# Performance work log

Measured on AMD Instinct MI355X. Metric: run time of the kernel, lower is better.

Reference implementation:

```python
"""Hybrid decoder layer with parallel head groups (Hymba-style).

Per layer (pre-RMSNorm residual sub-layers):
  1. parallel token mixer: one combined input projection whose columns are split into
     (a) dilated sliding-window attention (LongNet mixture of dilations): 3 dilation groups x 4
         query heads sharing 4 key/value heads, QK-norm, partial rotary; each group's branch
         gathers keys by stride and the three branches are merged per position by their
         softmax denominators -> 4 heads x 128;
     (b) multi-scale causal pooling mixer (PoolFormer style): 4 channel groups, trailing mean over
         2/4/8/16 positions minus the token, per-group linear map, per-channel scale -> 512;
     outputs concatenated -> one output projection.
  2. cross-attention (4 heads, QK-norm, no positions) into 256 memory tokens.
  3. dense SwiGLU FFN.
Inputs: x (BATCH, SEQ, D_MODEL) f32, mem (BATCH, 256, D_MODEL) f32, positions (BATCH, SEQ) int32,
plus per-layer weights stacked over DEPTH. Output: (BATCH, SEQ, D_MODEL).
"""
import jax, jax.numpy as jnp
from jax import lax

D_MODEL = 1024
BATCH = 2
SEQ = 8192
DEPTH = 1

HEAD_DIM = 128
ATT_HEADS = 4
DILATED_PAIRS = ((128, 1), (512, 4), (2048, 16))
N_DIL_GROUPS = len(DILATED_PAIRS)
Q_W = N_DIL_GROUPS * ATT_HEADS * HEAD_DIM
KV_W = ATT_HEADS * HEAD_DIM
POOL_WINDOWS = (2, 4, 8, 16)
N_POOL_GROUPS = len(POOL_WINDOWS)
POOL_GROUP_DIM = 128
POOL_W = N_POOL_GROUPS * POOL_GROUP_DIM
MIX_W = KV_W + POOL_W
IN_W = Q_W + 2 * KV_W + POOL_W
BLOCK = 128
ROT_DIM = HEAD_DIM // 4
ROT_HALF = ROT_DIM // 2
ROPE_THETA = 500000.0
N_MEM = 256
X_HEADS = 4
X_W = X_HEADS * HEAD_DIM
D_FF = ((8 * D_MODEL // 3 + 255) // 256) * 256
EPS = 1e-6
NEG_INF = -1e30


def rms_norm(x, g):
    xf = x.astype(jnp.float32)
    y = xf * lax.rsqrt(jnp.mean(xf * xf, axis=-1, keepdims=True) + EPS)
    return (y * g.astype(jnp.float32)).astype(x.dtype)


def rope_partial(t, cos, sin):
    ex = tuple(range(2, t.ndim - 1))
    c = jnp.expand_dims(cos, ex)
    s = jnp.expand_dims(sin, ex)
    tr = t[..., :ROT_DIM].astype(jnp.float32)
    x1, x2 = tr[..., :ROT_HALF], tr[..., ROT_HALF:]
    rot = jnp.concatenate([x1 * c - x2 * s, x2 * c + x1 * s], axis=-1).astype(t.dtype)
    return jnp.concatenate([rot, t[..., ROT_DIM:]], axis=-1)


def dilated_branch(q, k, v, window, dilation):
    """Causal dilated window attention. q,k,v (B,S,H,D), q pre-scaled.
    Query t attends to t - j*dilation for j = 0..window//dilation (keys gathered by stride:
    positions sharing t mod dilation form a subsequence, banded over 128-query blocks).
    Returns unnormalised accumulator (B,S,H,D), running max (B,S,H), denominator (B,S,H)."""
    B, S, H, D = q.shape
    n_back = window // dilation
    L = S // dilation
    nb = -(-L // BLOCK)
    Lp = nb * BLOCK

    def to_sub(t):
        t = t.astype(jnp.float32).reshape(B, L, dilation, H, D).transpose(0, 2, 3, 1, 4)
        return jnp.pad(t, ((0, 0), (0, 0), (0, 0), (0, Lp - L), (0, 0)))

    def windows(t):
        tp = jnp.pad(t, ((0, 0), (0, 0), (0, 0), (BLOCK, 0), (0, 0)))
        tp = tp.reshape(B, dilation, H, nb + 1, BLOCK, D)
        return jnp.concatenate([tp[:, :, :, :-1], tp[:, :, :, 1:]], axis=4)

    qb = to_sub(q).reshape(B, dilation, H, nb, BLOCK, D)
    kw = windows(to_sub(k))
    vw = windows(to_sub(v))
    s = jnp.einsum('bdhnqc,bdhnkc->bdhnqk', qb, kw)
    qi = jnp.arange(BLOCK)[:, None]
    kj = jnp.arange(2 * BLOCK)[None, :]
    delta = qi + BLOCK - kj
    key_idx = jnp.arange(nb)[:, None, None] * BLOCK - BLOCK + kj[None]
    valid = (delta >= 0) & (delta <= n_back) & (key_idx >= 0)
    s = jnp.where(valid, s, NEG_INF)
    m = jnp.max(s, axis=-1)
    p = jnp.exp(s - m[..., None])
    l = jnp.sum(p, axis=-1)
    acc = jnp.einsum('bdhnqk,bdhnkc->bdhnqc', p, vw)
    acc = acc.reshape(B, dilation, H, Lp, D)[:, :, :, :L].transpose(0, 3, 1, 2, 4).reshape(B, S, H, D)
    m = m.reshape(B, dilation, H, Lp)[..., :L].transpose(0, 3, 1, 2).reshape(B, S, H)
    l = l.reshape(B, dilation, H, Lp)[..., :L].transpose(0, 3, 1, 2).reshape(B, S, H)
    return acc, m, l


def pool_mixer(u, pool_w, pool_scale):
    """u (B,S,POOL_W): per channel group, causal trailing mean over w positions minus token,
    then per-group linear map and per-channel scale."""
    B, S, _ = u.shape
    uf = u.astype(jnp.float32).reshape(B, S, N_POOL_GROUPS, POOL_GROUP_DIM)
    c = jnp.cumsum(uf, axis=1)
    t = jnp.arange(S)
    outs = []
    for g, w in enumerate(POOL_WINDOWS):
        cg = c[:, :, g]
        shifted = jnp.pad(cg, ((0, 0), (w, 0), (0, 0)))[:, :S]
        count = jnp.minimum(t + 1, w).astype(jnp.float32)[None, :, None]
        outs.append((cg - shifted) / count - uf[:, :, g])
    d = jnp.stack(outs, axis=2).astype(u.dtype)
    y = jnp.einsum('bsgc,gce->bsge', d, pool_w).reshape(B, S, POOL_W)
    return y * pool_scale


def parallel_mixer(xn, cos, sin, w_in, q_norm_g, k_norm_g, pool_w, pool_scale, w_out):
    B, S, _ = xn.shape
    proj = xn @ w_in
    q, k, v, u = jnp.split(proj, [Q_W, Q_W + KV_W, Q_W + 2 * KV_W], axis=-1)
    q = q.reshape(B, S, N_DIL_GROUPS, ATT_HEADS, HEAD_DIM)
    k = k.reshape(B, S, ATT_HEADS, HEAD_DIM)
    v = v.reshape(B, S, ATT_HEADS, HEAD_DIM)
    q = rope_partial(rms_norm(q, q_norm_g), cos, sin) * (HEAD_DIM ** -0.5)
    k = rope_partial(rms_norm(k, k_norm_g), cos, sin)
    accs, ms, ls = [], [], []
    for g, (window, dilation) in enumerate(DILATED_PAIRS):
        a, m, l = dilated_branch(q[:, :, g], k, v, window, dilation)
        accs.append(a); ms.append(m); ls.append(l)
    ms = jnp.stack(ms)
    wts = jnp.exp(ms - jnp.max(ms, axis=0, keepdims=True))
    num = jnp.sum(wts[..., None] * jnp.stack(accs), axis=0)
    den = jnp.sum(wts * jnp.stack(ls), axis=0)
    attn = (num / den[..., None]).astype(xn.dtype).reshape(B, S, KV_W)
    pooled = pool_mixer(u, pool_w, pool_scale)
    return jnp.concatenate([attn, pooled], axis=-1) @ w_out


def memory_cross_attention(hn, mem_n, w_cq, w_ckv, cq_norm_g, ck_norm_g, w_co):
    B, S, _ = hn.shape
    M = mem_n.shape[1]
    q = (hn @ w_cq).reshape(B, S, X_HEADS, HEAD_DIM)
    k, v = jnp.split(mem_n @ w_ckv, 2, axis=-1)
    k = k.reshape(B, M, X_HEADS, HEAD_DIM)
    v = v.reshape(B, M, X_HEADS, HEAD_DIM)
    q = rms_norm(q, cq_norm_g).astype(jnp.float32) * (HEAD_DIM ** -0.5)
    k = rms_norm(k, ck_norm_g).astype(jnp.float32)
    p = jax.nn.softmax(jnp.einsum('bshd,bmhd->bhsm', q, k), axis=-1)
    o = jnp.einsum('bhsm,bmhd->bshd', p, v.astype(jnp.float32)).astype(hn.dtype)
    return o.reshape(B, S, X_W) @ w_co


def swiglu_ffn(hn, w_gate_up, w_down):
    g, u = jnp.split(hn @ w_gate_up, 2, axis=-1)
    return (jax.nn.silu(g) * u) @ w_down


def setup_inputs(seed: int = 0) -> dict:
    key = jax.random.key(seed)
    ks = jax.random.split(key, 24)
    f32 = jnp.float32

    def w(k, shape, fan_in):
        return jax.random.normal(k, shape, f32) * (fan_in ** -0.5)

    def gain(k, shape):
        return 1.0 + 0.02 * jax.random.normal(k, shape, f32)

    x = jax.random.normal(ks[0], (BATCH, SEQ, D_MODEL), f32)
    mem = jax.random.normal(ks[1], (BATCH, N_MEM, D_MODEL), f32)
    offset = jax.random.randint(ks[2], (BATCH, 1), 0, 4096, dtype=jnp.int32)
    positions = jnp.arange(SEQ, dtype=jnp.int32)[None, :] + offset
    return {
        "x": x,
        "mem": mem,
        "positions": positions,
        "mix_norm_g": gain(ks[3], (DEPTH, D_MODEL)),
        "w_in": w(ks[4], (DEPTH, D_MODEL, IN_W), D_MODEL),
        "q_norm_g": gain(ks[5], (DEPTH, HEAD_DIM)),
        "k_norm_g": gain(ks[6], (DEPTH, HEAD_DIM)),
        "pool_w": w(ks[7], (DEPTH, N_POOL_GROUPS, POOL_GROUP_DIM, POOL_GROUP_DIM), POOL_GROUP_DIM),
        "pool_scale": gain(ks[8], (DEPTH, POOL_W)),
        "w_out": w(ks[9], (DEPTH, MIX_W, D_MODEL), MIX_W),
        "cross_norm_g": gain(ks[10], (DEPTH, D_MODEL)),
        "mem_norm_g": gain(ks[11], (DEPTH, D_MODEL)),
        "w_cq": w(ks[12], (DEPTH, D_MODEL, X_W), D_MODEL),
        "w_ckv": w(ks[13], (DEPTH, D_MODEL, 2 * X_W), D_MODEL),
        "cq_norm_g": gain(ks[14], (DEPTH, HEAD_DIM)),
        "ck_norm_g": gain(ks[15], (DEPTH, HEAD_DIM)),
        "w_co": w(ks[16], (DEPTH, X_W, D_MODEL), X_W),
        "ffn_norm_g": gain(ks[17], (DEPTH, D_MODEL)),
        "w_gate_up": w(ks[18], (DEPTH, D_MODEL, 2 * D_FF), D_MODEL),
        "w_down": w(ks[19], (DEPTH, D_FF, D_MODEL), D_FF),
    }


def reference(x, mem, positions, mix_norm_g, w_in, q_norm_g, k_norm_g, pool_w, pool_scale, w_out,
              cross_norm_g, mem_norm_g, w_cq, w_ckv, cq_norm_g, ck_norm_g, w_co,
              ffn_norm_g, w_gate_up, w_down):
    inv_freq = ROPE_THETA ** (-jnp.arange(0, ROT_DIM, 2, dtype=jnp.float32) / ROT_DIM)
    ang = positions.astype(jnp.float32)[..., None] * inv_freq
    cos, sin = jnp.cos(ang), jnp.sin(ang)
    h = x
    for layer in range(DEPTH):
        h = h + parallel_mixer(rms_norm(h, mix_norm_g[layer]), cos, sin, w_in[layer],
                               q_norm_g[layer], k_norm_g[layer], pool_w[layer],
                               pool_scale[layer], w_out[layer])
        h = h + memory_cross_attention(rms_norm(h, cross_norm_g[layer]),
                                       rms_norm(mem, mem_norm_g[layer]), w_cq[layer],
                                       w_ckv[layer], cq_norm_g[layer], ck_norm_g[layer],
                                       w_co[layer])
        h = h + swiglu_ffn(rms_norm(h, ffn_norm_g[layer]), w_gate_up[layer], w_down[layer])
    return h
```

## Files before the change

kernel.hip:

```cpp
#include <hip/hip_runtime.h>
#include <hip/hip_cooperative_groups.h>
#include <cstdio>
#include <cstdint>
#include <cmath>
namespace cg = cooperative_groups;
namespace pg8 {
#define PG8_LAS __attribute__((address_space(3)))
typedef unsigned short bf16_t;
typedef short bf16x8 __attribute__((ext_vector_type(8)));
typedef float f32x4 __attribute__((ext_vector_type(4)));
typedef unsigned u32x4 __attribute__((ext_vector_type(4)));
constexpr int BM = 256, BK = 64, HALF = 128, HTB = HALF * BK * 2  , STAGE_BYTES = 8 * HTB, NXCD = 8, WGM = 8;

__host__ __device__ __forceinline__ int lds_byte(int r, int c) { const int st = (r >> 4) * 2 + (c >> 5), rr = r & 15, cc = c & 31, ob = rr * 64 + cc * 2; return st * 1024 + (ob ^ (((ob >> 9) & 1) << 5)); }
__host__ __device__ __forceinline__ void stage_rc(int b, int& R, int& C) { const int st = b / 1024, sb = b % 1024, swz = sb ^ (((sb >> 9) & 1) << 5); R = (st >> 1) * 16 + swz / 64; C = (st & 1) * 32 + (swz % 64) / 2; }
__host__ __device__ __forceinline__ int perm32(int rho) { const int n = rho >> 4, i = rho & 15; return 8 * (i >> 2) + 4 * n + (i & 3); }

struct Unit { int pm, pn; };
struct Gemm { const bf16_t* A; const bf16_t* Bt; int M, N, K; };

struct StaticOrder {
    int nM, nN, nwg, G, c;
    __host__ __device__ void init(int M, int N, int G_, int c_) { nM = M / BM; nN = N / BM; nwg = nM * nN; G = G_; c = c_; }
    __host__ __device__ bool next(int i, Unit& u) const {
// ... 149 lines not shown
#pragma unroll
                for (int m = 0; m < 4; ++m) { bf16_t* rowp = O + (size_t)(row0 + ai * HALF + m * 16) * 3072 + pn * BM + cw;
#pragma unroll
                    for (int bj = 0; bj < 2; ++bj) *(u32x4*)(rowp + bj * HALF) = pack8(acc[ai][bj][m][0], acc[ai][bj][m][1]); }
        } else {
            const bool isq = pn < 6; const float* g = isq ? gq : gk;
            const f32x4 g0 = *(const f32x4*)(g + cw), g1 = *(const f32x4*)(g + cw + 4);
            const float sc = isq ? 0.08838834764831845f : 1.0f;
            const float sg = (fq < 2) ? -1.0f : 1.0f;
#pragma unroll
            for (int ai = 0; ai < 2; ++ai)
#pragma unroll
                for (int m = 0; m < 4; ++m) { const int row = row0 + ai * HALF + m * 16;
                    f32x4 c0 = {0.f, 0.f, 0.f, 0.f}, c1 = c0, s0 = c0, s1 = c0;
                    if (wc == 0) { const float* cp = cosT + (size_t)row * 16 + 8 * (fq & 1); const float* sp = sinT + (size_t)row * 16 + 8 * (fq & 1);
                        c0 = *(const f32x4*)cp; c1 = *(const f32x4*)(cp + 4); s0 = *(const f32x4*)sp; s1 = *(const f32x4*)(sp + 4); }
                    bf16_t* rowp = O + (size_t)row * 3072 + pn * BM + cw;
#pragma unroll
                    for (int bj = 0; bj < 2; ++bj) { f32x4 v0 = acc[ai][bj][m][0], v1 = acc[ai][bj][m][1];
                        const float ss = quad_sum(sq8(v0, v1));
                        if (fq == 0) ssq[(size_t)row * 64 + (pn * 2 + bj) * 4 + wc] = ss;
                        v0 = v0 * g0; v1 = v1 * g1;
                        if (wc == 0) { f32x4 p0, p1;
#pragma unroll
                            for (int j = 0; j < 4; ++j) { p0[j] = __shfl_xor(v0[j], 32); p1[j] = __shfl_xor(v1[j], 32); }
                            v0 = v0 * c0 + (p0 * s0) * sg; v1 = v1 * c1 + (p1 * s1) * sg; }
                        v0 = v0 * sc; v1 = v1 * sc;
                        *(u32x4*)(rowp + bj * HALF) = pack8(v0, v1); } }
        }
    }
};
struct EpiRes {
    static constexpr bool PERM = true, AFTER_DRAIN = false;
    const float* base; float* outF; bf16_t* outB; float* rs;
    __device__ __forceinline__ void operator()(const f32x4 (&acc)[2][2][4][2], const Unit& u, int wr, int wc, int fr, int fq) const {
        const int row0 = u.pm * BM + wr * 64 + fr, col0 = u.pn * BM + wc * 32 + 8 * fq;
#pragma unroll
        for (int ai = 0; ai < 2; ++ai)
#pragma unroll
            for (int m = 0; m < 4; ++m) { const int row = row0 + ai * HALF + m * 16; const size_t off = (size_t)row * 1024 + col0; float ss = 0.f;
#pragma unroll
                for (int bj = 0; bj < 2; ++bj) { const float* bp = base + off + bj * HALF;
                    const f32x4 v0 = acc[ai][bj][m][0] + *(const f32x4*)bp, v1 = acc[ai][bj][m][1] + *(const f32x4*)(bp + 4);
                    *(f32x4*)(outF + off + bj * HALF) = v0; *(f32x4*)(outF + off + bj * HALF + 4) = v1;
                    if (outB) *(u32x4*)(outB + off + bj * HALF) = pack8(v0, v1);
                    ss += sq8(v0, v1); }
                if (rs) { ss = quad_sum(ss); if (fq == 0) rs[(size_t)row * 16 + u.pn * 4 + wc] = ss; } }
    }
};
struct EpiCq {
    static constexpr bool PERM = true, AFTER_DRAIN = false;
    const float* rs1; bf16_t* O; float* ssqc; const float* g;
    __device__ __forceinline__ void operator()(const f32x4 (&acc)[2][2][4][2], const Unit& u, int wr, int wc, int fr, int fq) const {
        const int row0 = u.pm * BM + wr * 64 + fr, cw = wc * 32 + 8 * fq;
        const f32x4 g0 = *(const f32x4*)(g + cw) * 0.08838834764831845f, g1 = *(const f32x4*)(g + cw + 4) * 0.08838834764831845f;
#pragma unroll
        for (int ai = 0; ai < 2; ++ai)
#pragma unroll
            for (int m = 0; m < 4; ++m) { const int row = row0 + ai * HALF + m * 16; const float rstd = row_rstd16(rs1, row);
                bf16_t* rowp = O + (size_t)row * 512 + u.pn * BM + cw;
#pragma unroll
                for (int bj = 0; bj < 2; ++bj) { f32x4 v0 = acc[ai][bj][m][0] * rstd, v1 = acc[ai][bj][m][1] * rstd;
                    const float ss = quad_sum(sq8(v0, v1));
                    if (fq == 0) ssqc[(size_t)row * 16 + (u.pn * 2 + bj) * 4 + wc] = ss;
                    *(u32x4*)(rowp + bj * HALF) = pack8(v0 * g0, v1 * g1); } }
    }
};
struct EpiKv {
    static constexpr bool PERM = true, AFTER_DRAIN = false;
    bf16_t* O; float* ssqm; const float* g;
    __device__ __forceinline__ void operator()(const f32x4 (&acc)[2][2][4][2], const Unit& u, int wr, int wc, int fr, int fq) const {
        const int row0 = u.pm * BM + wr * 64 + fr, cw = wc * 32 + 8 * fq; const bool isk = u.pn < 2;
        f32x4 g0 = {1.f, 1.f, 1.f, 1.f}, g1 = g0;
        if (isk) { g0 = *(const f32x4*)(g + cw); g1 = *(const f32x4*)(g + cw + 4); }
#pragma unroll
        for (int ai = 0; ai < 2; ++ai)
#pragma unroll
// ... 77 lines not shown
__device__ __forceinline__ void rms_rows2(const float* x0, const float* g0, bf16_t* o0, const float* x1, const float* g1, bf16_t* o1, bool has1, int lane) {
    const f32x4* xr0 = (const f32x4*)x0 + lane; const f32x4* xr1 = (const f32x4*)x1 + lane;
    f32x4 v0[4], v1[4]; float s0 = 0.f, s1 = 0.f;
#pragma unroll
    for (int j = 0; j < 4; ++j) { v0[j] = xr0[64 * j]; v1[j] = xr1[64 * j]; }
#pragma unroll
    for (int j = 0; j < 4; ++j) { s0 += (v0[j][0] * v0[j][0] + v0[j][1] * v0[j][1]) + (v0[j][2] * v0[j][2] + v0[j][3] * v0[j][3]); s1 += (v1[j][0] * v1[j][0] + v1[j][1] * v1[j][1]) + (v1[j][2] * v1[j][2] + v1[j][3] * v1[j][3]); }
    const float r0 = rsqrtf(wave_sum(s0) * (1.0f / 1024.0f) + 1e-6f), r1 = rsqrtf(wave_sum(s1) * (1.0f / 1024.0f) + 1e-6f);
    const f32x4* gr0 = (const f32x4*)g0 + lane; const f32x4* gr1 = (const f32x4*)g1 + lane;
    u32x2* p0 = (u32x2*)o0 + lane; u32x2* p1 = (u32x2*)o1 + lane;
#pragma unroll
    for (int j = 0; j < 4; ++j) { const f32x4 y = v0[j] * r0 * gr0[64 * j]; u32x2 w; w.x = pg8::cvt_pk_bf16(y[0], y[1]); w.y = pg8::cvt_pk_bf16(y[2], y[3]); p0[64 * j] = w; }
    if (has1) {
#pragma unroll
        for (int j = 0; j < 4; ++j) { const f32x4 y = v1[j] * r1 * gr1[64 * j]; u32x2 w; w.x = pg8::cvt_pk_bf16(y[0], y[1]); w.y = pg8::cvt_pk_bf16(y[2], y[3]); p1[64 * j] = w; } }
}
__device__ __forceinline__ void sincos_d(float ang, float& s, float& c) {
    const double x = (double)ang; const double kq = rint(x * 0.63661977236758134308);
    const double r = (x - kq * 1.5707963267948966192) - kq * 6.123233995736766036e-17; const double r2 = r * r;
    double sp = -7.6471637318198164759e-13; sp = sp * r2 + 1.6059043836821614599e-10; sp = sp * r2 - 2.5052108385441718775e-08; sp = sp * r2 + 2.7557319223985890653e-06;
    sp = sp * r2 - 1.9841269841269841270e-04; sp = sp * r2 + 8.3333333333333333333e-03; sp = sp * r2 - 1.6666666666666666667e-01; sp = r + r * r2 * sp;
    double cp = 4.7794773323873852974e-14; cp = cp * r2 - 1.1470745597729724714e-11; cp = cp * r2 + 2.0876756987868098979e-09; cp = cp * r2 - 2.7557319223985890653e-07;
    cp = cp * r2 + 2.4801587301587301587e-05; cp = cp * r2 - 1.3888888888888888889e-03; cp = cp * r2 + 4.1666666666666666667e-02; cp = cp * r2 - 0.5; cp = 1.0 + r2 * cp;
    const int q = (int)((long long)kq & 3);
    const double sv = (q & 1) ? cp : sp, cv = (q & 1) ? sp : cp;
    s = (float)((q & 2) ? -sv : sv); c = (float)(((q + 1) & 2) ? -cv : cv);
}

__device__ __forceinline__ s16x4 vtr(LAS unsigned char* p) { return __builtin_bit_cast(s16x4, __builtin_amdgcn_ds_read_tr16_b64_v4i16((LAS s16x4*)p)); }
struct AD {
    const bf16_t* qb; long qstep; const float* sq; long sqstep; const bf16_t* kb; const bf16_t* vb; long kstep; int ks0; const float* sk; long skstep;
    bf16_t* ob; long ostep; float* ml; long mlstep; bool nb0; };
struct KVR { u32x4 kr[8], vr[8]; f32x4 sp; };
__device__ __forceinline__ void attn_load(const AD& d, KVR& R, int tid) {
    const int c = tid & 15, rr = tid >> 4;
#pragma unroll
    for (int it = 0; it < 8; ++it) { int sidx = d.ks0 + rr + 32 * it; sidx = sidx < 0 ? 0 : sidx; const long off = (long)sidx * d.kstep + 8 * c;
        R.kr[it] = *(const u32x4*)(d.kb + off); R.vr[it] = *(const u32x4*)(d.vb + off); }
    { int sidx = d.ks0 + (tid & 255); sidx = sidx < 0 ? 0 : sidx; R.sp = *(const f32x4*)(d.sk + (long)sidx * d.skstep); }
}
__device__ __forceinline__ void attn_store(LAS unsigned char* lds, const KVR& R, int tid) {
    const int c = tid & 15, rr = tid >> 4;
#pragma unroll
    for (int it = 0; it < 8; ++it) { const int row = rr + 32 * it;
        *(LAS u32x4*)(lds + A_KOFF + row * KST + c * 16) = R.kr[it]; *(LAS u32x4*)(lds + A_VOFF + row * KST + c * 16) = R.vr[it]; }
    if (tid < 256) ((LAS float*)(lds + A_RKOFF))[tid] = rsqrtf(((R.sp[0] + R.sp[1]) + (R.sp[2] + R.sp[3])) * (1.0f / 128.0f) + 1e-6f);
}
struct QR { bf16x8 qf[4]; f32x4 sp; };
__device__ __forceinline__ void attn_loadq(const AD& d, QR& Q, int lane, int wave) {
    const int fr = lane & 15, fq = lane >> 4, qi = wave * 16 + fr;
#pragma unroll
    for (int ks = 0; ks < 4; ++ks) Q.qf[ks] = *(const bf16x8*)(d.qb + (long)qi * d.qstep + 32 * ks + 8 * fq);
    Q.sp = *(const f32x4*)(d.sq + (long)qi * d.sqstep);
}
template <int NT, bool MASK>
__device__ __forceinline__ void attn_compute(LAS unsigned char* lds, const AD& d, const QR& Q, int lane, int wave) {
    const int fr = lane & 15, fq = lane >> 4, qi = wave * 16 + fr;
    const float rq = rsqrtf(((Q.sp[0] + Q.sp[1]) + (Q.sp[2] + Q.sp[3])) * (1.0f / 128.0f) + 1e-6f);
    const int ts = MASK ? (wave < 6 ? wave : 6) : 0;
    f32x4 s[NT];
#pragma unroll
    for (int tt = 0; tt < NT; ++tt) { s[tt] = (f32x4){0.f, 0.f, 0.f, 0.f};
#pragma unroll
        for (int ks = 0; ks < 4; ++ks) { const bf16x8 kf = *(const LAS bf16x8*)(lds + A_KOFF + (16 * (ts + tt) + fr) * KST + (32 * ks + 8 * fq) * 2);
            s[tt] = __builtin_amdgcn_mfma_f32_16x16x32_bf16(kf, Q.qf[ks], s[tt], 0, 0, 0); } }
    float mx = -3.0e38f;
#pragma unroll
    for (int tt = 0; tt < NT; ++tt) { const f32x4 rk4 = *(const LAS f32x4*)(lds + A_RKOFF + (16 * (ts + tt) + 4 * fq) * 4);
#pragma unroll
        for (int j = 0; j < 4; ++j) { const int kj = 16 * (ts + tt) + 4 * fq + j; float v = s[tt][j] * rq * rk4[j];
            if (MASK) { const bool valid = (kj >= qi) && (kj <= qi + 128) && (!d.nb0 || kj >= 128); v = valid ? v : -1.0e30f; }
            s[tt][j] = v; mx = fmaxf(mx, v); } }
    mx = fmaxf(mx, __shfl_xor(mx, 16)); mx = fmaxf(mx, __shfl_xor(mx, 32));
    float l = 0.f;
#pragma unroll
    for (int tt = 0; tt < NT; ++tt)
#pragma unroll
        for (int j = 0; j < 4; ++j) { const float p = __expf(s[tt][j] - mx); s[tt][j] = p; l += p; }
    l = pg8::quad_sum(l);
    f32x4 o[8];
#pragma unroll
    for (int dt = 0; dt < 8; ++dt) o[dt] = (f32x4){0.f, 0.f, 0.f, 0.f};
    const int q4 = fr >> 2, p4 = fr & 3;
#pragma unroll
    for (int pr = 0; pr < NT / 2; ++pr) { const bf16x8 pf = __builtin_bit_cast(bf16x8, pg8::pack8(s[2 * pr], s[2 * pr + 1]));
        LAS unsigned char* v0p = lds + A_VOFF + (16 * (ts + 2 * pr) + 4 * fq + q4) * KST + 8 * p4;
#pragma unroll
        for (int dt = 0; dt < 8; ++dt) { const s16x4 a0 = vtr(v0p + 32 * dt), a1 = vtr(v0p + 16 * KST + 32 * dt);
            const bf16x8 vf = __builtin_shufflevector(a0, a1, 0, 1, 2, 3, 4, 5, 6, 7);
            o[dt] = __builtin_amdgcn_mfma_f32_16x16x32_bf16(vf, pf, o[dt], 0, 0, 0); } }
    const float inv = 1.0f / l;
#pragma unroll
    for (int dt = 0; dt < 8; ++dt) { u32x2 w; w.x = pg8::cvt_pk_bf16(o[dt][0] * inv, o[dt][1] * inv); w.y = pg8::cvt_pk_bf16(o[dt][2] * inv, o[dt][3] * inv);
        *(u32x2*)(d.ob + (long)qi * d.ostep + 16 * dt + 4 * fq) = w; }
    if (d.ml && fq == 0) { d.ml[(long)qi * d.mlstep] = mx; d.ml[(long)qi * d.mlstep + 1] = l; }
}
__device__ __forceinline__ AD dil_desc(int u, bf16_t* BIG, float* SSQ, bf16_t* OG, float* ML) {
    const int g = u >> 9, rem = u & 511, b = rem >> 8, rem2 = rem & 255, h = rem2 & 3, blk = rem2 >> 2;
    const int dil = 1 << (2 * g), nbs = 64 >> (2 * g), r = blk / nbs, nb = blk % nbs;
    const long row0 = (long)b * SEQ + r, qrow = row0 + (long)dil * 128 * nb;
    AD d; d.qb = BIG + qrow * INW + (g * 4 + h) * 128; d.qstep = (long)dil * INW; d.sq = SSQ + qrow * 64 + (g * 4 + h) * 4; d.sqstep = (long)dil * 64;
    d.kb = BIG + row0 * INW + 1536 + h * 128; d.vb = BIG + row0 * INW + 2048 + h * 128; d.kstep = (long)dil * INW; d.ks0 = 128 * (nb - 1); d.sk = SSQ + row0 * 64 + (12 + h) * 4; d.skstep = (long)dil * 64;
    d.ob = OG + (size_t)g * M * 512 + qrow * 512 + h * 128; d.ostep = (long)dil * 512; d.ml = ML + (((size_t)g * M + qrow) * 4 + h) * 2; d.mlstep = (long)dil * 8; d.nb0 = nb == 0; return d;
}
__device__ __forceinline__ AD cross_desc(int u, bf16_t* QC, float* SSQC, bf16_t* MEMKV, float* SSQM, bf16_t* OC) {
    const int h = u & 3, qb = u >> 2, b = qb >> 6; const long qrow = (long)qb * 128;
    AD d; d.qb = QC + qrow * 512 + h * 128; d.qstep = 512; d.sq = SSQC + qrow * 16 + h * 4; d.sqstep = 16;
    d.kb = MEMKV + (size_t)b * NMEM * 1024 + h * 128; d.vb = d.kb + 512; d.kstep = 1024; d.ks0 = 0; d.sk = SSQM + (size_t)b * NMEM * 16 + h * 4; d.skstep = 16;
    d.ob = OC + qrow * 512 + h * 128; d.ostep = 512; d.ml = nullptr; d.mlstep = 0; d.nb0 = false; return d;
}

#define XB_TMO      128
#define XB_XCNT(j)  (256  + 64 * (j))
#define XB_XSUB(j)  (1280 + 64 * (j))
#define XB_XGEN(j)  (2304 + 64 * (j))
#define XB_TOP      3328
#define XB_TOPGEN   3392
#define XCD_BAR_WORDS 3456
#define XB_SPIN_CAP (1u << 18)

__device__ __forceinline__ unsigned xb_ld(unsigned* p)              { return __hip_atomic_load(p, __ATOMIC_RELAXED, __HIP_MEMORY_SCOPE_AGENT); }
__device__ __forceinline__ unsigned xb_add(unsigned* p, unsigned v) { return __hip_atomic_fetch_add(p, v, __ATOMIC_RELAXED, __HIP_MEMORY_SCOPE_AGENT); }
__device__ __forceinline__ unsigned xb_xcc_id() { return (unsigned)__builtin_amdgcn_s_getreg((3 << 11) | 20) & 0xFu; }
#define XB_SPIN(cond, bar) do { unsigned _sp = 0; while (cond) { __builtin_amdgcn_s_sleep(1); \
    if ((++_sp & 255u) == 0u) { if (xb_ld(&(bar)[XB_TMO])) break; if (_sp > XB_SPIN_CAP) { atomicAdd(&(bar)[XB_TMO], 1u); break; } } } } while (0)

struct XcdBarrier {
    unsigned* bar; unsigned x;
    volatile LAS unsigned* st;
};

__device__ __forceinline__ XcdBarrier xcd_barrier_post(unsigned* bar, volatile LAS unsigned* st) {
// ... 64 lines not shown
    unsigned char* ws = a.ws;
    volatile LAS unsigned* xst = (volatile LAS unsigned*)(lds + XB_LDS_OFF);
    if (threadIdx.x < 2) xst[threadIdx.x] = 0u;
    __syncthreads();
    const XcdBarrier xbar = xcd_barrier_post((unsigned*)ws, xst);
    if (ws == nullptr) grid.sync();
    const float* x = a.in[0]; const float* mem = a.in[1]; const int* pos = (const int*)a.in[2];
    bf16_t* Win = (bf16_t*)(ws + WS_WIN); bf16_t* Wout = (bf16_t*)(ws + WS_WOUT); bf16_t* Wcq = (bf16_t*)(ws + WS_WCQ); bf16_t* Wckv = (bf16_t*)(ws + WS_WCKV);
    bf16_t* Wco = (bf16_t*)(ws + WS_WCO); bf16_t* Wgu = (bf16_t*)(ws + WS_WGU); bf16_t* Wdn = (bf16_t*)(ws + WS_WDN);
    float* SSQ = (float*)(ws + WS_SSQ); float* COS = (float*)(ws + WS_COS); float* SIN = (float*)(ws + WS_SIN); float* RS1 = (float*)(ws + WS_RS1); float* RS2 = (float*)(ws + WS_RS2);
    float* SSQC = (float*)(ws + WS_SSQC); bf16_t* MEMN = (bf16_t*)(ws + WS_MEMN); bf16_t* MEMKV = (bf16_t*)(ws + WS_MEMKV); float* SSQM = (float*)(ws + WS_SSQM); float* ML = (float*)(ws + WS_ML);
    bf16_t* BA = (bf16_t*)(ws + WS_A); bf16_t* BB = (bf16_t*)(ws + WS_B); bf16_t* OG = (bf16_t*)(ws + WS_OG); bf16_t* QC = (bf16_t*)(ws + WS_QC); bf16_t* OC = (bf16_t*)(ws + WS_OC);
    bf16_t* BIG = (bf16_t*)(ws + WS_BIG);

    for (int rep = 0; rep < REP_P0; ++rep)
    {
        const int lane = pg8::fresh_lane(), tid = wave * 64 + lane;
        LAS float* scr = (LAS float*)(lds + wave * 16384);
        const int gw = bx * 8 + wave, NGW = G * 8;
        constexpr int I_IN = 16 * 96, I_OUT = 8 * 32, I_CQ = 16 * 16, I_CKV = 16 * 32, I_CO = 8 * 32, I_GU = 16 * 176, I_DN = 44 * 32;
        constexpr int NITEMS = I_IN + I_OUT + I_CQ + I_CKV + I_CO + I_GU + I_DN;
        for (int it = gw; it < NITEMS; it += NGW) {
            int r = it;
            if (r < I_IN) { tr_item<0>(a.in[4], INW, INW, nullptr, Win, 1024, scr, r, lane); continue; } r -= I_IN;
            if (r < I_OUT) { tr_item<0>(a.in[9], 1024, 1024, nullptr, Wout, 1024, scr, r, lane); continue; } r -= I_OUT;
            if (r < I_CQ) { tr_item<0>(a.in[12], 512, 512, a.in[10], Wcq, 1024, scr, r, lane); continue; } r -= I_CQ;
            if (r < I_CKV) { tr_item<0>(a.in[13], 1024, 1024, nullptr, Wckv, 1024, scr, r, lane); continue; } r -= I_CKV;
            if (r < I_CO) { tr_item<0>(a.in[16], 1024, 1024, nullptr, Wco, 512, scr, r, lane); continue; } r -= I_CO;
            if (r < I_GU) { tr_item<1>(a.in[18], 2 * DFF, 2 * DFF, a.in[17], Wgu, 1024, scr, r, lane); continue; } r -= I_GU;
            tr_item<0>(a.in[19], 1024, 1024, nullptr, Wdn, DFF, scr, r, lane);
        }
        {
            const float* pw = a.in[7]; const float* psc = a.in[8]; const float* wo = a.in[9];
            for (int idx = bx * 512 + tid; idx < 512 * 1024; idx += G * 512) { const int n = idx & 1023, kc = idx >> 10, g = kc >> 7;
                const float* pr = pw + (size_t)kc * 128; const float* sc = psc + g * 128; const float* wr_ = wo + (size_t)(512 + g * 128) * 1024 + n; float acc = 0.f;
#pragma unroll 8
                for (int e = 0; e < 128; ++e) acc += pr[e] * sc[e] * wr_[(size_t)e * 1024];
                Wout[(size_t)n * 1024 + 512 + kc] = (bf16_t)(pg8::cvt_pk_bf16(acc, 0.f) & 0xffffu); }
        }
        for (int m = gw; m < M + 512; m += 2 * NGW) { const int m1 = m + NGW; const bool has1 = m1 < M + 512; const int mb = has1 ? m1 : m;
            const float* xa = m < M ? x + (size_t)m * DM : mem + (size_t)(m - M) * DM; const float* ga = m < M ? a.in[3] : a.in[11]; bf16_t* oa = m < M ? BA + (size_t)m * DM : MEMN + (size_t)(m - M) * DM;
            const float* xb = mb < M ? x + (size_t)mb * DM : mem + (size_t)(mb - M) * DM; const float* gb = mb < M ? a.in[3] : a.in[11]; bf16_t* ob = mb < M ? BA + (size_t)mb * DM : MEMN + (size_t)(mb - M) * DM;
            rms_rows2(xa, ga, oa, xb, gb, ob, has1, lane);
        }
        for (int idx = bx * 512 + tid; idx < M * 16; idx += G * 512) { const int row = idx >> 4, i = idx & 15;
            const float ang = (float)pos[row] * a.invf[i]; float s, c; sincos_d(ang, s, c); COS[idx] = c; SIN[idx] = s; }
    }
    for (int rep = 0; rep < REP_SYNC; ++rep) xcd_barrier(xbar);

    for (int rep = 0; rep < REP_P1; ++rep)
    {
        pg8::Gemm g{BA, Win, M, INW, 1024}; pg8::StaticOrder S; S.init(M, INW, G, bx);
        pg8::EpiProj E{BIG, SSQ, COS, SIN, a.in[5], a.in[6]};
        pg8::gemm_phase<pg8::EpiProj, pg8::StaticOrder, true, true>(lds, g, S, E, wave);
    }
    for (int rep = 0; rep < REP_SYNC; ++rep) xcd_barrier(xbar);

    for (int rep = 0; rep < REP_P2; ++rep)
    { const int lane = pg8::fresh_lane(), tid = wave * 64 + lane;
      KVR R; int u = bx;
      if (u < 1536) { const AD d = dil_desc(u, BIG, SSQ, OG, ML); attn_load(d, R, tid); }
      for (; u < 1536; u += G) {
        const AD d = dil_desc(u, BIG, SSQ, OG, ML);
        attn_store(lds, R, tid); QR Q; attn_loadq(d, Q, lane, wave);
        __syncthreads();
        if (u + G < 1536) { const AD dn = dil_desc(u + G, BIG, SSQ, OG, ML); attn_load(dn, R, tid); }
        attn_compute<10, true>(lds, d, Q, lane, wave);
        __syncthreads();
      } }
    for (int rep = 0; rep < REP_SYNC; ++rep) xcd_barrier(xbar);

    for (int rep = 0; rep < REP_P2B; ++rep)
    { const int lane = pg8::fresh_lane(), tid = wave * 64 + lane; const long gt = (long)bx * 512 + tid, NTH = (long)G * 512;
      for (long i0 = gt; i0 < (long)M * 64; i0 += 2 * NTH) {
          const long i1 = i0 + NTH; const bool has1 = i1 < (long)M * 64; const long ii[2] = {i0, has1 ? i1 : i0};
          float mm[2][3], ll[2][3]; u32x4 og[2][3];
#pragma unroll
          for (int q = 0; q < 2; ++q) { const int row = (int)(ii[q] >> 6), c = (int)(ii[q] & 63), h = c >> 4;
#pragma unroll
              for (int g = 0; g < 3; ++g) { const float* p = ML + (((size_t)g * M + row) * 4 + h) * 2; mm[q][g] = p[0]; ll[q][g] = p[1]; og[q][g] = *(const u32x4*)(OG + (size_t)g * M * 512 + (size_t)row * 512 + c * 8); } }
#pragma unroll
          for (int q = 0; q < 2; ++q) { const int row = (int)(ii[q] >> 6), c = (int)(ii[q] & 63);
              const float mmax = fmaxf(mm[q][0], fmaxf(mm[q][1], mm[q][2])); float w[3], den = 0.f;
#pragma unroll
              for (int g = 0; g < 3; ++g) { w[g] = __expf(mm[q][g] - mmax) * ll[q][g]; den += w[g]; }
              const float inv = 1.0f / den; float o[8];
#pragma unroll
              for (int j = 0; j < 8; ++j) o[j] = 0.f;
#pragma unroll
              for (int g = 0; g < 3; ++g) { float f[8]; unpack8(og[q][g], f); const float wg = w[g] * inv;
#pragma unroll
                  for (int j = 0; j < 8; ++j) o[j] += wg * f[j]; }
              if (q == 0 || has1) *(u32x4*)(BA + (size_t)row * DM + c * 8) = pg8::pack8((f32x4){o[0], o[1], o[2], o[3]}, (f32x4){o[4], o[5], o[6], o[7]}); }
      }
#define POOL_GROUP(GP, W) \
      for (long i = gt; i < (long)M * 16; i += NTH) { const int row = (int)(i >> 4), ch = (int)(i & 15), t = row & (SEQ - 1); \
          const bf16_t* up = BIG + (size_t)row * INW + 2560 + (GP) * 128 + ch * 8; u32x4 ld[W]; \
          _Pragma("unroll") for (int k = 0; k < (W); ++k) ld[k] = *(const u32x4*)(up - (size_t)(k <= t ? k : 0) * INW); \
          float f0[8], sum[8]; unpack8(ld[0], f0); \
          _Pragma("unroll") for (int j = 0; j < 8; ++j) sum[j] = f0[j]; \
          _Pragma("unroll") for (int k = 1; k < (W); ++k) { float f[8]; unpack8(ld[k], f); const float v = k <= t ? 1.f : 0.f; \
              _Pragma("unroll") for (int j = 0; j < 8; ++j) sum[j] += v * f[j]; } \
          const int cnt = (t + 1) < (W) ? (t + 1) : (W); const float ic = 1.0f / (float)cnt; float d[8]; \
          _Pragma("unroll") for (int j = 0; j < 8; ++j) d[j] = sum[j] * ic - f0[j]; \
          *(u32x4*)(BA + (size_t)row * DM + 512 + (GP) * 128 + ch * 8) = pg8::pack8((f32x4){d[0], d[1], d[2], d[3]}, (f32x4){d[4], d[5], d[6], d[7]}); }
      POOL_GROUP(0, 2) POOL_GROUP(1, 4) POOL_GROUP(2, 8) POOL_GROUP(3, 16)
#undef POOL_GROUP
    }
    for (int rep = 0; rep < REP_SYNC; ++rep) xcd_barrier(xbar);

    for (int rep = 0; rep < REP_P3; ++rep)
    {
        pg8::Gemm g{BA, Wout, M, 1024, 1024}; pg8::StaticOrder S; S.init(M, 1024, G, bx);
        pg8::EpiRes E{x, a.out, BB, RS1};
        pg8::gemm_phase<pg8::EpiRes, pg8::StaticOrder, true, true>(lds, g, S, E, wave);
    }
    for (int rep = 0; rep < REP_SYNC; ++rep) xcd_barrier(xbar);

    for (int rep = 0; rep < REP_P4; ++rep)
    {
        const bool split = G >= 136;
        if (!split || bx < G - 8) {
            pg8::Gemm g{BB, Wcq, M, 512, 1024}; pg8::StaticOrder S; S.init(M, 512, split ? G - 8 : G, bx);
            pg8::EpiCq E{RS1, QC, SSQC, a.in[14]};
            pg8::gemm_phase<pg8::EpiCq, pg8::StaticOrder, true, true>(lds, g, S, E, wave);
        }
        if (!split || bx >= G - 8) {
            pg8::Gemm g{MEMN, Wckv, 512, 1024, 1024}; pg8::StaticOrder S; S.init(512, 1024, split ? 8 : G, split ? bx - (G - 8) : bx);
            pg8::EpiKv E{MEMKV, SSQM, a.in[15]};
            pg8::gemm_phase<pg8::EpiKv, pg8::StaticOrder, true, true>(lds, g, S, E, wave);
        }
    }
    for (int rep = 0; rep < REP_SYNC; ++rep) xcd_barrier(xbar);

    for (int rep = 0; rep < REP_P5; ++rep)
    { const int lane = pg8::fresh_lane(), tid = wave * 64 + lane;
      KVR R; int u = bx;
      if (u < 512) { const AD d = cross_desc(u, QC, SSQC, MEMKV, SSQM, OC); attn_load(d, R, tid); }
      for (; u < 512; u += G) {
        const AD d = cross_desc(u, QC, SSQC, MEMKV, SSQM, OC);
        attn_store(lds, R, tid); QR Q; attn_loadq(d, Q, lane, wave);
        __syncthreads();
        if (u + G < 512) { const AD dn = cross_desc(u + G, QC, SSQC, MEMKV, SSQM, OC); attn_load(dn, R, tid); }
        attn_compute<16, false>(lds, d, Q, lane, wave);
        __syncthreads();
      } }
    for (int rep = 0; rep < REP_SYNC; ++rep) xcd_barrier(xbar);

    for (int rep = 0; rep < REP_P6; ++rep)
    {
        pg8::Gemm g{OC, Wco, M, 1024, 512}; pg8::StaticOrder S; S.init(M, 1024, G, bx);
        pg8::EpiRes E{a.out, a.out, BA, RS2};
        pg8::gemm_phase<pg8::EpiRes, pg8::StaticOrder, true, true>(lds, g, S, E, wave);
    }
    for (int rep = 0; rep < REP_SYNC; ++rep) xcd_barrier(xbar);

    for (int rep = 0; rep < REP_P7; ++rep)
    {
        pg8::Gemm g{BA, Wgu, M, 2 * DFF, 1024}; pg8::StaticOrder S; S.init(M, 2 * DFF, G, bx);
        pg8::EpiSwiglu E{RS2, BIG};
        pg8::gemm_phase<pg8::EpiSwiglu, pg8::StaticOrder, true, true>(lds, g, S, E, wave);
    }
    for (int rep = 0; rep < REP_SYNC; ++rep) xcd_barrier(xbar);

    for (int rep = 0; rep < REP_P8; ++rep)
    {
        pg8::Gemm g{BIG, Wdn, M, 1024, DFF}; pg8::StaticOrder S; S.init(M, 1024, G, bx);
        pg8::EpiRes E{a.out, a.out, nullptr, nullptr};
        pg8::gemm_phase<pg8::EpiRes, pg8::StaticOrder, true, true>(lds, g, S, E, wave);
    }
}

extern "C" void kernel_launch(void* const* d_in, const int* in_sizes, int n_in, void* d_out, int out_size, void* d_ws, size_t ws_size, hipStream_t stream) {
    static int grid_blocks = 0;
    if (grid_blocks == 0) {
        if (n_in != 20 || ws_size < WS_END) { fprintf(stderr, "kernel_launch: unexpected inputs (n_in %d, ws %zu)\n", n_in, ws_size); grid_blocks = -1; return; }
        int dev = 0, cus = 0, per_cu = 0;
        hipGetDevice(&dev); hipDeviceGetAttribute(&cus, hipDeviceAttributeMultiprocessorCount, dev);
        if (hipFuncSetAttribute((const void*)fwd, hipFuncAttributeMaxDynamicSharedMemorySize, LDS_BYTES) != hipSuccess) { fprintf(stderr, "kernel_launch: hipFuncSetAttribute failed\n"); }
        if (hipOccupancyMaxActiveBlocksPerMultiprocessor(&per_cu, (const void*)fwd, 512, LDS_BYTES) != hipSuccess || per_cu < 1) { fprintf(stderr, "kernel_launch: occupancy query says %d\n", per_cu); per_cu = 1; }
        (void)hipGetLastError();
        grid_blocks = cus * 1;
        if (grid_blocks < 1) grid_blocks = 1;
    }
    if (grid_blocks < 0) return;
    if (hipMemsetAsync(d_ws, 0, 16384, stream) != hipSuccess) { fprintf(stderr, "kernel_launch: memset failed\n"); return; }
    Args a{};
    for (int i = 0; i < 20; ++i) a.in[i] = (const float*)d_in[i];
    a.out = (float*)d_out; a.ws = (unsigned char*)d_ws;
    for (int i = 0; i < 16; ++i) a.invf[i] = (float)std::pow(500000.0, -(double)i / 16.0);
    void* args[] = {&a};
    hipError_t e = hipLaunchCooperativeKernel((const void*)fwd, dim3(grid_blocks), dim3(512), args, LDS_BYTES, stream);
    if (e != hipSuccess) fprintf(stderr, "cooperative launch failed: %s (grid %d)\n", hipGetErrorString(e), grid_blocks);
}
```

Before: 760.7 us.

## Chain dilated-attention blocks to reuse K/V halves, keep residual stream in bf16

Dilated attention work is regrouped into chains of consecutive query blocks per (group, batch, head, residue). Each step loads only the new 128-key half and flips a parity so the overlapping half already in LDS is reused, which cuts global K/V traffic roughly in half. The residual epilogues now read and write the bf16 copies (BB, BA) instead of round-tripping the f32 output, so only the last GEMM writes f32, which lowers precision in the residual path. Cross attention drops its register prefetch, and the pooling weight fold is vectorised over four output columns.

```diff
diff --git a/kernel.hip b/kernel.hip
--- a/kernel.hip
+++ b/kernel.hip
@@ -205,7 +205,7 @@
 };
 struct EpiRes {
     static constexpr bool PERM = true, AFTER_DRAIN = false;
-    const float* base; float* outF; bf16_t* outB; float* rs;
+    const float* baseF; const bf16_t* baseB; float* outF; bf16_t* outB; float* rs;
     __device__ __forceinline__ void operator()(const f32x4 (&acc)[2][2][4][2], const Unit& u, int wr, int wc, int fr, int fq) const {
         const int row0 = u.pm * BM + wr * 64 + fr, col0 = u.pn * BM + wc * 32 + 8 * fq;
 #pragma unroll
@@ -213,9 +213,13 @@
 #pragma unroll
             for (int m = 0; m < 4; ++m) { const int row = row0 + ai * HALF + m * 16; const size_t off = (size_t)row * 1024 + col0; float ss = 0.f;
 #pragma unroll
-                for (int bj = 0; bj < 2; ++bj) { const float* bp = base + off + bj * HALF;
-                    const f32x4 v0 = acc[ai][bj][m][0] + *(const f32x4*)bp, v1 = acc[ai][bj][m][1] + *(const f32x4*)(bp + 4);
-                    *(f32x4*)(outF + off + bj * HALF) = v0; *(f32x4*)(outF + off + bj * HALF + 4) = v1;
+                for (int bj = 0; bj < 2; ++bj) { f32x4 b0, b1;
+                    if (baseF) { const float* bp = baseF + off + bj * HALF; b0 = *(const f32x4*)bp; b1 = *(const f32x4*)(bp + 4); }
+                    else { const u32x4 w = *(const u32x4*)(baseB + off + bj * HALF);
+                        b0 = (f32x4){__uint_as_float(w.x << 16), __uint_as_float(w.x & 0xffff0000u), __uint_as_float(w.y << 16), __uint_as_float(w.y & 0xffff0000u)};
+                        b1 = (f32x4){__uint_as_float(w.z << 16), __uint_as_float(w.z & 0xffff0000u), __uint_as_float(w.w << 16), __uint_as_float(w.w & 0xffff0000u)}; }
+                    const f32x4 v0 = acc[ai][bj][m][0] + b0, v1 = acc[ai][bj][m][1] + b1;
+                    if (outF) { *(f32x4*)(outF + off + bj * HALF) = v0; *(f32x4*)(outF + off + bj * HALF + 4) = v1; }
                     if (outB) *(u32x4*)(outB + off + bj * HALF) = pack8(v0, v1);
                     ss += sq8(v0, v1); }
                 if (rs) { ss = quad_sum(ss); if (fq == 0) rs[(size_t)row * 16 + u.pn * 4 + wc] = ss; } }
@@ -359,19 +363,27 @@
     const bf16_t* qb; long qstep; const float* sq; long sqstep; const bf16_t* kb; const bf16_t* vb; long kstep; int ks0; const float* sk; long skstep;
     bf16_t* ob; long ostep; float* ml; long mlstep; bool nb0; };
 struct KVR { u32x4 kr[8], vr[8]; f32x4 sp; };
-__device__ __forceinline__ void attn_load(const AD& d, KVR& R, int tid) {
+__device__ __forceinline__ void attn_load(const AD& d, KVR& R, int tid, bool first) {
     const int c = tid & 15, rr = tid >> 4;
 #pragma unroll
-    for (int it = 0; it < 8; ++it) { int sidx = d.ks0 + rr + 32 * it; sidx = sidx < 0 ? 0 : sidx; const long off = (long)sidx * d.kstep + 8 * c;
+    for (int it = 0; it < 4; ++it) { const int sidx = d.ks0 + 128 + rr + 32 * it; const long off = (long)sidx * d.kstep + 8 * c;
         R.kr[it] = *(const u32x4*)(d.kb + off); R.vr[it] = *(const u32x4*)(d.vb + off); }
-    { int sidx = d.ks0 + (tid & 255); sidx = sidx < 0 ? 0 : sidx; R.sp = *(const f32x4*)(d.sk + (long)sidx * d.skstep); }
-}
-__device__ __forceinline__ void attn_store(LAS unsigned char* lds, const KVR& R, int tid) {
+    if (first) {
+#pragma unroll
+        for (int it = 4; it < 8; ++it) { int sidx = d.ks0 + rr + 32 * (it - 4); sidx = sidx < 0 ? 0 : sidx; const long off = (long)sidx * d.kstep + 8 * c;
+            R.kr[it] = *(const u32x4*)(d.kb + off); R.vr[it] = *(const u32x4*)(d.vb + off); } }
+    { int sidx = d.ks0 + ((tid + 128) & 255); sidx = sidx < 0 ? 0 : sidx; R.sp = *(const f32x4*)(d.sk + (long)sidx * d.skstep); }
+}
+__device__ __forceinline__ void attn_store(LAS unsigned char* lds, const KVR& R, int tid, bool first, int par) {
     const int c = tid & 15, rr = tid >> 4;
 #pragma unroll
-    for (int it = 0; it < 8; ++it) { const int row = rr + 32 * it;
+    for (int it = 0; it < 4; ++it) { const int row = (128 + rr + 32 * it) ^ (128 * par);
         *(LAS u32x4*)(lds + A_KOFF + row * KST + c * 16) = R.kr[it]; *(LAS u32x4*)(lds + A_VOFF + row * KST + c * 16) = R.vr[it]; }
-    if (tid < 256) ((LAS float*)(lds + A_RKOFF))[tid] = rsqrtf(((R.sp[0] + R.sp[1]) + (R.sp[2] + R.sp[3])) * (1.0f / 128.0f) + 1e-6f);
+    if (first) {
+#pragma unroll
+        for (int it = 4; it < 8; ++it) { const int row = (rr + 32 * (it - 4)) ^ (128 * par);
+            *(LAS u32x4*)(lds + A_KOFF + row * KST + c * 16) = R.kr[it]; *(LAS u32x4*)(lds + A_VOFF + row * KST + c * 16) = R.vr[it]; } }
+    if (tid < 128 || (first && tid < 256)) ((LAS float*)(lds + A_RKOFF))[((tid + 128) & 255) ^ (128 * par)] = rsqrtf(((R.sp[0] + R.sp[1]) + (R.sp[2] + R.sp[3])) * (1.0f / 128.0f) + 1e-6f);
 }
 struct QR { bf16x8 qf[4]; f32x4 sp; };
 __device__ __forceinline__ void attn_loadq(const AD& d, QR& Q, int lane, int wave) {
@@ -381,7 +393,7 @@
     Q.sp = *(const f32x4*)(d.sq + (long)qi * d.sqstep);
 }
 template <int NT, bool MASK>
-__device__ __forceinline__ void attn_compute(LAS unsigned char* lds, const AD& d, const QR& Q, int lane, int wave) {
+__device__ __forceinline__ void attn_compute(LAS unsigned char* lds, const AD& d, const QR& Q, int lane, int wave, int par) {
     const int fr = lane & 15, fq = lane >> 4, qi = wave * 16 + fr;
     const float rq = rsqrtf(((Q.sp[0] + Q.sp[1]) + (Q.sp[2] + Q.sp[3])) * (1.0f / 128.0f) + 1e-6f);
     const int ts = MASK ? (wave < 6 ? wave : 6) : 0;
@@ -389,11 +401,11 @@
 #pragma unroll
     for (int tt = 0; tt < NT; ++tt) { s[tt] = (f32x4){0.f, 0.f, 0.f, 0.f};
 #pragma unroll
-        for (int ks = 0; ks < 4; ++ks) { const bf16x8 kf = *(const LAS bf16x8*)(lds + A_KOFF + (16 * (ts + tt) + fr) * KST + (32 * ks + 8 * fq) * 2);
+        for (int ks = 0; ks < 4; ++ks) { const bf16x8 kf = *(const LAS bf16x8*)(lds + A_KOFF + (((16 * (ts + tt)) ^ (128 * par)) + fr) * KST + (32 * ks + 8 * fq) * 2);
             s[tt] = __builtin_amdgcn_mfma_f32_16x16x32_bf16(kf, Q.qf[ks], s[tt], 0, 0, 0); } }
     float mx = -3.0e38f;
 #pragma unroll
-    for (int tt = 0; tt < NT; ++tt) { const f32x4 rk4 = *(const LAS f32x4*)(lds + A_RKOFF + (16 * (ts + tt) + 4 * fq) * 4);
+    for (int tt = 0; tt < NT; ++tt) { const f32x4 rk4 = *(const LAS f32x4*)(lds + A_RKOFF + (((16 * (ts + tt)) ^ (128 * par)) + 4 * fq) * 4);
 #pragma unroll
         for (int j = 0; j < 4; ++j) { const int kj = 16 * (ts + tt) + 4 * fq + j; float v = s[tt][j] * rq * rk4[j];
             if (MASK) { const bool valid = (kj >= qi) && (kj <= qi + 128) && (!d.nb0 || kj >= 128); v = valid ? v : -1.0e30f; }
@@ -411,9 +423,10 @@
     const int q4 = fr >> 2, p4 = fr & 3;
 #pragma unroll
     for (int pr = 0; pr < NT / 2; ++pr) { const bf16x8 pf = __builtin_bit_cast(bf16x8, pg8::pack8(s[2 * pr], s[2 * pr + 1]));
-        LAS unsigned char* v0p = lds + A_VOFF + (16 * (ts + 2 * pr) + 4 * fq + q4) * KST + 8 * p4;
-#pragma unroll
-        for (int dt = 0; dt < 8; ++dt) { const s16x4 a0 = vtr(v0p + 32 * dt), a1 = vtr(v0p + 16 * KST + 32 * dt);
+        LAS unsigned char* v0p = lds + A_VOFF + (((16 * (ts + 2 * pr)) ^ (128 * par)) + 4 * fq + q4) * KST + 8 * p4;
+        LAS unsigned char* v1p = lds + A_VOFF + (((16 * (ts + 2 * pr + 1)) ^ (128 * par)) + 4 * fq + q4) * KST + 8 * p4;
+#pragma unroll
+        for (int dt = 0; dt < 8; ++dt) { const s16x4 a0 = vtr(v0p + 32 * dt), a1 = vtr(v1p + 32 * dt);
             const bf16x8 vf = __builtin_shufflevector(a0, a1, 0, 1, 2, 3, 4, 5, 6, 7);
             o[dt] = __builtin_amdgcn_mfma_f32_16x16x32_bf16(vf, pf, o[dt], 0, 0, 0); } }
     const float inv = 1.0f / l;
@@ -422,9 +435,14 @@
         *(u32x2*)(d.ob + (long)qi * d.ostep + 16 * dt + 4 * fq) = w; }
     if (d.ml && fq == 0) { d.ml[(long)qi * d.mlstep] = mx; d.ml[(long)qi * d.mlstep + 1] = l; }
 }
-__device__ __forceinline__ AD dil_desc(int u, bf16_t* BIG, float* SSQ, bf16_t* OG, float* ML) {
-    const int g = u >> 9, rem = u & 511, b = rem >> 8, rem2 = rem & 255, h = rem2 & 3, blk = rem2 >> 2;
-    const int dil = 1 << (2 * g), nbs = 64 >> (2 * g), r = blk / nbs, nb = blk % nbs;
+__device__ __forceinline__ int chain_len(int ch) { return ch < 256 ? 4 : 2; }
+__device__ __forceinline__ AD dil_desc(int ch, int i, bf16_t* BIG, float* SSQ, bf16_t* OG, float* ML) {
+    int g, b, h, r, nb;
+    if (ch < 256) { g = ch >> 7; const int c = ch & 127;
+        if (g == 0) { const int combo = c >> 4; b = combo >> 2; h = combo & 3; r = 0; nb = (c & 15) * 4 + i; }
+        else { const int combo = c >> 2; b = combo >> 4; h = (combo >> 2) & 3; r = combo & 3; nb = (c & 3) * 4 + i; } }
+    else { g = 2; const int c = ch - 256, seq = c >> 1; b = seq >> 6; h = (seq >> 4) & 3; r = seq & 15; nb = (c & 1) * 2 + i; }
+    const int dil = 1 << (2 * g);
     const long row0 = (long)b * SEQ + r, qrow = row0 + (long)dil * 128 * nb;
     AD d; d.qb = BIG + qrow * INW + (g * 4 + h) * 128; d.qstep = (long)dil * INW; d.sq = SSQ + qrow * 64 + (g * 4 + h) * 4; d.sqstep = (long)dil * 64;
     d.kb = BIG + row0 * INW + 1536 + h * 128; d.vb = BIG + row0 * INW + 2048 + h * 128; d.kstep = (long)dil * INW; d.ks0 = 128 * (nb - 1); d.sk = SSQ + row0 * 64 + (12 + h) * 4; d.skstep = (long)dil * 64;
@@ -555,11 +573,12 @@
         }
         {
             const float* pw = a.in[7]; const float* psc = a.in[8]; const float* wo = a.in[9];
-            for (int idx = bx * 512 + tid; idx < 512 * 1024; idx += G * 512) { const int n = idx & 1023, kc = idx >> 10, g = kc >> 7;
-                const float* pr = pw + (size_t)kc * 128; const float* sc = psc + g * 128; const float* wr_ = wo + (size_t)(512 + g * 128) * 1024 + n; float acc = 0.f;
-#pragma unroll 8
-                for (int e = 0; e < 128; ++e) acc += pr[e] * sc[e] * wr_[(size_t)e * 1024];
-                Wout[(size_t)n * 1024 + 512 + kc] = (bf16_t)(pg8::cvt_pk_bf16(acc, 0.f) & 0xffffu); }
+            for (int idx = bx * 512 + tid; idx < 512 * 256; idx += G * 512) { const int n4 = (idx & 255) * 4, kc = idx >> 8, g = kc >> 7;
+                const float* pr = pw + (size_t)kc * 128; const float* sc = psc + g * 128; const float* wr_ = wo + (size_t)(512 + g * 128) * 1024 + n4; f32x4 acc = {0.f, 0.f, 0.f, 0.f};
+#pragma unroll 16
+                for (int e = 0; e < 128; ++e) acc += *(const f32x4*)(wr_ + (size_t)e * 1024) * (pr[e] * sc[e]);
+#pragma unroll
+                for (int j = 0; j < 4; ++j) Wout[(size_t)(n4 + j) * 1024 + 512 + kc] = (bf16_t)(pg8::cvt_pk_bf16(acc[j], 0.f) & 0xffffu); }
         }
         for (int m = gw; m < M + 512; m += 2 * NGW) { const int m1 = m + NGW; const bool has1 = m1 < M + 512; const int mb = has1 ? m1 : m;
             const float* xa = m < M ? x + (size_t)m * DM : mem + (size_t)(m - M) * DM; const float* ga = m < M ? a.in[3] : a.in[11]; bf16_t* oa = m < M ? BA + (size_t)m * DM : MEMN + (size_t)(m - M) * DM;
@@ -581,15 +600,17 @@
 
     for (int rep = 0; rep < REP_P2; ++rep)
     { const int lane = pg8::fresh_lane(), tid = wave * 64 + lane;
-      KVR R; int u = bx;
-      if (u < 1536) { const AD d = dil_desc(u, BIG, SSQ, OG, ML); attn_load(d, R, tid); }
-      for (; u < 1536; u += G) {
-        const AD d = dil_desc(u, BIG, SSQ, OG, ML);
-        attn_store(lds, R, tid); QR Q; attn_loadq(d, Q, lane, wave);
+      KVR R; int ch = bx, i = 0;
+      if (ch < 512) { const AD d = dil_desc(ch, 0, BIG, SSQ, OG, ML); attn_load(d, R, tid, true); }
+      while (ch < 512) {
+        const AD d = dil_desc(ch, i, BIG, SSQ, OG, ML); const int par = i & 1;
+        attn_store(lds, R, tid, i == 0, par); QR Q; attn_loadq(d, Q, lane, wave);
         __syncthreads();
-        if (u + G < 1536) { const AD dn = dil_desc(u + G, BIG, SSQ, OG, ML); attn_load(dn, R, tid); }
-        attn_compute<10, true>(lds, d, Q, lane, wave);
+        int ni = i + 1, nch = ch; if (ni == chain_len(ch)) { ni = 0; nch = ch + G; }
+        if (nch < 512) { const AD dn = dil_desc(nch, ni, BIG, SSQ, OG, ML); attn_load(dn, R, tid, ni == 0); }
+        attn_compute<10, true>(lds, d, Q, lane, wave, par);
         __syncthreads();
+        ch = nch; i = ni;
       } }
     for (int rep = 0; rep < REP_SYNC; ++rep) xcd_barrier(xbar);
 
@@ -635,7 +656,7 @@
     for (int rep = 0; rep < REP_P3; ++rep)
     {
         pg8::Gemm g{BA, Wout, M, 1024, 1024}; pg8::StaticOrder S; S.init(M, 1024, G, bx);
-        pg8::EpiRes E{x, a.out, BB, RS1};
+        pg8::EpiRes E{x, nullptr, nullptr, BB, RS1};
         pg8::gemm_phase<pg8::EpiRes, pg8::StaticOrder, true, true>(lds, g, S, E, wave);
     }
     for (int rep = 0; rep < REP_SYNC; ++rep) xcd_barrier(xbar);
@@ -658,14 +679,12 @@
 
     for (int rep = 0; rep < REP_P5; ++rep)
     { const int lane = pg8::fresh_lane(), tid = wave * 64 + lane;
-      KVR R; int u = bx;
-      if (u < 512) { const AD d = cross_desc(u, QC, SSQC, MEMKV, SSQM, OC); attn_load(d, R, tid); }
-      for (; u < 512; u += G) {
+      for (int u = bx; u < 512; u += G) {
         const AD d = cross_desc(u, QC, SSQC, MEMKV, SSQM, OC);
-        attn_store(lds, R, tid); QR Q; attn_loadq(d, Q, lane, wave);
+        { KVR R; attn_load(d, R, tid, true); attn_store(lds, R, tid, true, 0); }
+        QR Q; attn_loadq(d, Q, lane, wave);
         __syncthreads();
-        if (u + G < 512) { const AD dn = cross_desc(u + G, QC, SSQC, MEMKV, SSQM, OC); attn_load(dn, R, tid); }
-        attn_compute<16, false>(lds, d, Q, lane, wave);
+        attn_compute<16, false>(lds, d, Q, lane, wave, 0);
         __syncthreads();
       } }
     for (int rep = 0; rep < REP_SYNC; ++rep) xcd_barrier(xbar);
@@ -673,7 +692,7 @@
     for (int rep = 0; rep < REP_P6; ++rep)
     {
         pg8::Gemm g{OC, Wco, M, 1024, 512}; pg8::StaticOrder S; S.init(M, 1024, G, bx);
-        pg8::EpiRes E{a.out, a.out, BA, RS2};
+        pg8::EpiRes E{nullptr, BB, nullptr, BA, RS2};
         pg8::gemm_phase<pg8::EpiRes, pg8::StaticOrder, true, true>(lds, g, S, E, wave);
     }
     for (int rep = 0; rep < REP_SYNC; ++rep) xcd_barrier(xbar);
@@ -689,7 +708,7 @@
     for (int rep = 0; rep < REP_P8; ++rep)
     {
         pg8::Gemm g{BIG, Wdn, M, 1024, DFF}; pg8::StaticOrder S; S.init(M, 1024, G, bx);
-        pg8::EpiRes E{a.out, a.out, nullptr, nullptr};
+        pg8::EpiRes E{nullptr, BA, a.out, nullptr, nullptr};
         pg8::gemm_phase<pg8::EpiRes, pg8::StaticOrder, true, true>(lds, g, S, E, wave);
     }
 }
```

After: 675.0 us. 1.13x faster.
